# Kernel optimization log

Measured on AMD Instinct MI355X. Metric: run time of the kernel, lower is better.

## Reference

```python
import jax, jax.numpy as jnp
from jax import lax

D_MODEL = 1024
BATCH = 8
SEQ = 8192
DEPTH = 4
DEC_BATCH = 16
DEC_SEQ = 64

CHUNK = 64
N_MIXERS = 2
N_HGRN_LAYERS = (DEPTH + N_MIXERS - 1) // N_MIXERS
N_GLA_LAYERS = DEPTH // N_MIXERS
HGRN_HEAD_DIM = 128
HGRN_HEADS = D_MODEL // HGRN_HEAD_DIM
HGRN_WIDTH = HGRN_HEADS * HGRN_HEAD_DIM
GLA_HEADS = 4
GLA_KEY_DIM = D_MODEL // (2 * GLA_HEADS)
GLA_VAL_DIM = D_MODEL // GLA_HEADS
GLA_GATE_RANK = 16
GLA_TAU = 16.0
MEM_TOKENS = 256
MEM_HEADS = 4
MEM_HEAD_DIM = 128
MEM_WIDTH = MEM_HEADS * MEM_HEAD_DIM
D_FF = 2816
ALPHA = (2.0 * DEPTH) ** 0.25
BETA = (8.0 * DEPTH) ** -0.25
LN_EPS = 1e-5
RMS_EPS = 1e-6
GATE_CLAMP = 1.0 - 1e-6
HGRN_SPLITS = (HGRN_WIDTH, 2 * HGRN_WIDTH, 3 * HGRN_WIDTH, 4 * HGRN_WIDTH)
HGRN_IN = 4 * HGRN_WIDTH + MEM_WIDTH
HGRN_MIX_WIDTH = HGRN_WIDTH + MEM_WIDTH
GLA_QK = GLA_HEADS * GLA_KEY_DIM
GLA_V = GLA_HEADS * GLA_VAL_DIM
GLA_SPLITS = (GLA_QK, 2 * GLA_QK, 2 * GLA_QK + GLA_V, 2 * GLA_QK + 2 * GLA_V, 2 * GLA_QK + 2 * GLA_V + GLA_GATE_RANK)
GLA_IN = 2 * GLA_QK + 2 * GLA_V + GLA_GATE_RANK + MEM_WIDTH
GLA_MIX_WIDTH = GLA_V + MEM_WIDTH


def layer_norm(x, gain, bias):
    xf = x.astype(jnp.float32)
    mu = jnp.mean(xf, axis=-1, keepdims=True)
    var = jnp.mean(jnp.square(xf - mu), axis=-1, keepdims=True)
    return ((xf - mu) * lax.rsqrt(var + LN_EPS) * gain + bias).astype(x.dtype)


def swiglu(x, w_gate, w_up, w_down):
    return (jax.nn.silu(x @ w_gate) * (x @ w_up)) @ w_down


def gated_linear_attention(q, k, v, log_a, s0):
    B, L, H, K = q.shape
    V = v.shape[-1]
    C = min(CHUNK, L)
    N = L // C
    f32 = jnp.float32

    def chunks(t):
        return t.astype(f32).reshape(B, N, C, H, t.shape[-1]).swapaxes(0, 1)

    causal = jnp.tril(jnp.ones((C, C), dtype=bool))[None, :, :, None, None]

    def step(s, blk):
        qc, kc, vc, gc = blk
        b = jnp.cumsum(gc, axis=1)
        diff = b[:, :, None] - b[:, None]
        decay = jnp.where(causal, jnp.exp(jnp.minimum(diff, 0.0)), 0.0)
        scores = jnp.einsum('bthk,btshk,bshk->bhts', qc, decay, kc)
        o = (jnp.einsum('bhts,bshv->bthv', scores, vc)
             + jnp.einsum('bthk,bhkv->bthv', qc * jnp.exp(b), s))
        b_last = b[:, -1]
        s = (jnp.exp(b_last)[..., None] * s
             + jnp.einsum('bshk,bshv->bhkv', kc * jnp.exp(b_last[:, None] - b), vc))
        return s, o

    s_final, o = lax.scan(step, s0.astype(f32), (chunks(q), chunks(k), chunks(v), chunks(log_a)))
    return o.swapaxes(0, 1).reshape(B, L, H, V), s_final.astype(s0.dtype)


def head_rmsnorm_gate(o, gain, gate, dtype):
    B, L, H, V = o.shape
    o = o * lax.rsqrt(jnp.mean(o * o, axis=-1, keepdims=True) + RMS_EPS)
    return (o.reshape(B, L, H * V) * gain * jax.nn.silu(gate.astype(jnp.float32))).astype(dtype)


def hgrn2_mixer(x, w_in, lower_bound, norm_gain, s0):
    B, L, _ = x.shape
    q, f, i, g, xq = jnp.split(x @ w_in, HGRN_SPLITS, axis=-1)
    heads = lambda t: t.reshape(B, L, HGRN_HEADS, HGRN_HEAD_DIM)
    f32 = f.astype(jnp.float32)
    k = (1.0 - lower_bound) * jax.nn.sigmoid(-f32)
    log_f = jnp.log1p(-jnp.minimum(k, GATE_CLAMP))
    q = jax.nn.silu(q) * HGRN_HEAD_DIM ** -0.5
    o, s = gated_linear_attention(heads(q), heads(k), heads(i), heads(log_f), s0)
    return head_rmsnorm_gate(o, norm_gain, g, x.dtype), xq, s


def gla_mixer(x, w_in, w_gate2, b_gate, norm_gain, s0):
    B, L, _ = x.shape
    q, k, v, r, ga, xq = jnp.split(x @ w_in, GLA_SPLITS, axis=-1)
    heads_k = lambda t: t.reshape(B, L, GLA_HEADS, GLA_KEY_DIM)
    log_a = jax.nn.log_sigmoid((ga @ w_gate2 + b_gate).astype(jnp.float32)) / GLA_TAU
    o, s = gated_linear_attention(heads_k(q) * GLA_KEY_DIM ** -0.5, heads_k(k),
                                  v.reshape(B, L, GLA_HEADS, GLA_VAL_DIM), heads_k(log_a), s0)
    return head_rmsnorm_gate(o, norm_gain, r, x.dtype), xq, s


def memory_attention(xq, mem_k, mem_v):
    B, L, _ = xq.shape
    q = xq.reshape(B, L, MEM_HEADS, MEM_HEAD_DIM)
    s = jnp.einsum('blhd,bmhd->bhlm', q, mem_k).astype(jnp.float32) * MEM_HEAD_DIM ** -0.5
    p = jax.nn.softmax(s, axis=-1).astype(mem_v.dtype)
    return jnp.einsum('bhlm,bmhd->blhd', p, mem_v).reshape(B, L, MEM_WIDTH)


def run_trunk(x, mem_k, mem_v, s_hgrn, s_gla, ffn_w_gate, ffn_w_up, ffn_w_down, ln_gain, ln_bias,
              hgrn_w_in, hgrn_lb_logits, hgrn_norm, hgrn_w_out,
              gla_w_in, gla_w_gate2, gla_b_gate, gla_norm, gla_w_out):
    sm = jax.nn.softmax(hgrn_lb_logits.astype(jnp.float32), axis=0)
    lower_bounds = jnp.cumsum(sm, axis=0) - sm[0]
    new_h, new_g = [], []
    for layer in range(DEPTH):
        x = layer_norm(ALPHA * x + 0.5 * swiglu(x, ffn_w_gate[layer, 0], ffn_w_up[layer, 0], ffn_w_down[layer, 0]),
                       ln_gain[layer, 0], ln_bias[layer, 0])
        j = layer // N_MIXERS
        if layer % N_MIXERS == 0:
            mix, xq, s = hgrn2_mixer(x, hgrn_w_in[j], lower_bounds[j], hgrn_norm[j], s_hgrn[j])
            w_out = hgrn_w_out[j]
            new_h.append(s)
        else:
            mix, xq, s = gla_mixer(x, gla_w_in[j], gla_w_gate2[j], gla_b_gate[j], gla_norm[j], s_gla[j])
            w_out = gla_w_out[j]
            new_g.append(s)
        xo = memory_attention(xq, mem_k[layer], mem_v[layer])
        x = layer_norm(ALPHA * x + jnp.concatenate([mix, xo], axis=-1) @ w_out,
                       ln_gain[layer, 1], ln_bias[layer, 1])
        x = layer_norm(ALPHA * x + 0.5 * swiglu(x, ffn_w_gate[layer, 1], ffn_w_up[layer, 1], ffn_w_down[layer, 1]),
                       ln_gain[layer, 2], ln_bias[layer, 2])
    return x, jnp.stack(new_h), jnp.stack(new_g)


def setup_inputs(seed: int = 0) -> dict:
    key = jax.random.key(seed)
    ks = jax.random.split(key, 26)
    nrm = lambda k, shape, scale: jax.random.normal(k, shape, jnp.float32) * scale
    d = D_MODEL
    hgrn_col_scale = jnp.concatenate([jnp.ones((2 * HGRN_WIDTH,)), BETA * jnp.ones((HGRN_WIDTH,)),
                                      jnp.ones((HGRN_WIDTH + MEM_WIDTH,))])
    gla_col_scale = jnp.concatenate([jnp.ones((2 * GLA_QK,)), BETA * jnp.ones((GLA_V,)),
                                     jnp.ones((GLA_V + GLA_GATE_RANK + MEM_WIDTH,))])
    return {
        'x_prompt': nrm(ks[0], (BATCH, SEQ, d), 1.0),
        'x_sample': nrm(ks[1], (DEC_BATCH, DEC_SEQ, d), 1.0),
        'mem_prompt': nrm(ks[2], (BATCH, MEM_TOKENS, d), 1.0),
        'cache_mem_k': nrm(ks[3], (DEPTH, DEC_BATCH, MEM_TOKENS, MEM_HEADS, MEM_HEAD_DIM), 1.0),
        'cache_mem_v': nrm(ks[4], (DEPTH, DEC_BATCH, MEM_TOKENS, MEM_HEADS, MEM_HEAD_DIM), BETA),
        'state_hgrn': nrm(ks[5], (N_HGRN_LAYERS, DEC_BATCH, HGRN_HEADS, HGRN_HEAD_DIM, HGRN_HEAD_DIM), 0.5),
        'state_gla': nrm(ks[6], (N_GLA_LAYERS, DEC_BATCH, GLA_HEADS, GLA_KEY_DIM, GLA_VAL_DIM), 1.0),
        'ffn_w_gate': nrm(ks[7], (DEPTH, 2, d, D_FF), d ** -0.5),
        'ffn_w_up': nrm(ks[8], (DEPTH, 2, d, D_FF), d ** -0.5),
        'ffn_w_down': nrm(ks[9], (DEPTH, 2, D_FF, d), BETA * D_FF ** -0.5),
        'ln_gain': 1.0 + nrm(ks[10], (DEPTH, 3, d), 0.02),
        'ln_bias': nrm(ks[11], (DEPTH, 3, d), 0.02),
        'hgrn_w_in': nrm(ks[12], (N_HGRN_LAYERS, d, HGRN_IN), d ** -0.5) * hgrn_col_scale,
        'hgrn_lb_logits': nrm(ks[13], (N_HGRN_LAYERS, HGRN_WIDTH), 0.5),
        'hgrn_norm': 1.0 + nrm(ks[14], (N_HGRN_LAYERS, HGRN_WIDTH), 0.02),
        'hgrn_w_out': nrm(ks[15], (N_HGRN_LAYERS, HGRN_MIX_WIDTH, d), BETA * HGRN_MIX_WIDTH ** -0.5),
        'gla_w_in': nrm(ks[16], (N_GLA_LAYERS, d, GLA_IN), d ** -0.5) * gla_col_scale,
        'gla_w_gate2': nrm(ks[17], (N_GLA_LAYERS, GLA_GATE_RANK, GLA_QK), GLA_GATE_RANK ** -0.5),
        'gla_b_gate': nrm(ks[18], (N_GLA_LAYERS, GLA_QK), 0.1),
        'gla_norm': 1.0 + nrm(ks[19], (N_GLA_LAYERS, GLA_V), 0.02),
        'gla_w_out': nrm(ks[20], (N_GLA_LAYERS, GLA_MIX_WIDTH, d), BETA * GLA_MIX_WIDTH ** -0.5),
        'mem_w_k': nrm(ks[21], (DEPTH, d, MEM_WIDTH), d ** -0.5),
        'mem_w_v': nrm(ks[22], (DEPTH, d, MEM_WIDTH), BETA * d ** -0.5),
    }


def reference(x_prompt, x_sample, mem_prompt, cache_mem_k, cache_mem_v, state_hgrn, state_gla,
              ffn_w_gate, ffn_w_up, ffn_w_down, ln_gain, ln_bias,
              hgrn_w_in, hgrn_lb_logits, hgrn_norm, hgrn_w_out,
              gla_w_in, gla_w_gate2, gla_b_gate, gla_norm, gla_w_out, mem_w_k, mem_w_v):
    weights = (ffn_w_gate, ffn_w_up, ffn_w_down, ln_gain, ln_bias,
               hgrn_w_in, hgrn_lb_logits, hgrn_norm, hgrn_w_out,
               gla_w_in, gla_w_gate2, gla_b_gate, gla_norm, gla_w_out)
    b = x_prompt.shape[0]
    mem_k_prompt = jnp.einsum('bmd,ldc->lbmc', mem_prompt, mem_w_k).reshape(DEPTH, b, MEM_TOKENS, MEM_HEADS, MEM_HEAD_DIM)
    mem_v_prompt = jnp.einsum('bmd,ldc->lbmc', mem_prompt, mem_w_v).reshape(DEPTH, b, MEM_TOKENS, MEM_HEADS, MEM_HEAD_DIM)
    zeros_h = jnp.zeros((N_HGRN_LAYERS, b, HGRN_HEADS, HGRN_HEAD_DIM, HGRN_HEAD_DIM), x_prompt.dtype)
    zeros_g = jnp.zeros((N_GLA_LAYERS, b, GLA_HEADS, GLA_KEY_DIM, GLA_VAL_DIM), x_prompt.dtype)
    y_prompt, state_hgrn_prompt, state_gla_prompt = run_trunk(
        x_prompt, mem_k_prompt, mem_v_prompt, zeros_h, zeros_g, *weights)
    y_sample, state_hgrn_sample, state_gla_sample = run_trunk(
        x_sample, cache_mem_k, cache_mem_v, state_hgrn, state_gla, *weights)
    return (y_prompt, y_sample, state_hgrn_prompt, state_gla_prompt, mem_k_prompt, mem_v_prompt,
            state_hgrn_sample, state_gla_sample)
```

## Files before the change

kernel.hip:

```cpp
#include <hip/hip_runtime.h>
#include <hip/hip_cooperative_groups.h>
#include <cstdio>
namespace cg = cooperative_groups;

#ifndef ONE_LAUNCH
#define ONE_LAUNCH 1
#endif

#define LAS __attribute__((address_space(3)))
typedef unsigned short bf16_t;
typedef short bf16x8 __attribute__((ext_vector_type(8)));
typedef float f32x4 __attribute__((ext_vector_type(4)));
typedef float f32x2 __attribute__((ext_vector_type(2)));
typedef unsigned u32x4 __attribute__((ext_vector_type(4)));
typedef unsigned u32x2 __attribute__((ext_vector_type(2)));
typedef __bf16 nbf2 __attribute__((ext_vector_type(2)));

constexpr int D = 1024, MP = 65536, MS = 1024, MROWS = MP + MS, FF = 2816;
constexpr int HG_LD = 4608, GL_LD = 4096;
constexpr float ALPHA = 1.6817928305074292f;
constexpr int NTHR = 512;
constexpr int LDS_BYTES = 144 * 1024;
constexpr int LDS_ST_OFF = 143360;
constexpr int NCHUNK = MROWS / 64;
// ... 46 lines not shown
#define MFMA16(a, b, c) __builtin_amdgcn_mfma_f32_16x16x32_bf16((a), (b), (c), 0, 0, 0)

constexpr int BM = 256, BK = 64, HALF = 128, HTB = HALF * BK * 2, NXCD = 8, WGM = 8;
__device__ __forceinline__ int lds_byte(int r, int c) { const int st = (r >> 4) * 2 + (c >> 5), rr = r & 15, cc = c & 31, ob = rr * 64 + cc * 2; return st * 1024 + (ob ^ (((ob >> 9) & 1) << 5)); }
__device__ __forceinline__ void stage_rc(int b, int& R, int& C) { const int st = b / 1024, sb = b % 1024, swz = sb ^ (((sb >> 9) & 1) << 5); R = (st >> 1) * 16 + swz / 64; C = (st & 1) * 32 + (swz % 64) / 2; }
__device__ __forceinline__ int perm32(int rho) { const int n = rho >> 4, i = rho & 15; return 8 * (i >> 2) + 4 * n + (i & 3); }

struct Unit { int pm, pn; };
struct StaticOrder {
    int nM, nN, nwg, G, c;
    __device__ __forceinline__ void init(int M, int N, int G_, int c_) { nM = M / BM; nN = N / BM; nwg = nM * nN; G = G_; c = c_; }
    __device__ __forceinline__ bool next(int i, Unit& u) const {
        const long L = (long)i * G + c; if (L >= nwg) return false;
        int wgid = (int)L; { const int q = nwg / NXCD, r = nwg % NXCD, xcd = wgid % NXCD, off = wgid / NXCD; wgid = (xcd < r ? xcd * (q + 1) : r * (q + 1) + (xcd - r) * q) + off; }
        const int nig = WGM * nN, gid = wgid / nig, fm = gid * WGM, gsz = (nM - fm) < WGM ? (nM - fm) : WGM;
        u.pm = fm + ((wgid % nig) % gsz); u.pn = (wgid % nig) / gsz; return true;
    }
};

enum { EPI_SWIGLU = 0, EPI_BF16 = 1, EPI_RES = 2, EPI_MEMKV = 3 };
struct Epi { int mode; bf16_t* ob; int ldo; float* xf; float scale; float* mk_out; float* mv_out; bf16_t* mkb; bf16_t* mvb;
             const float* st_in; const float* v1; const float* v2; float* st_out; bf16_t* ybf; };
__device__ __forceinline__ void row_mu_rstd(const LAS float* XS, bool has, int rl, float& mu, float& rstd) {
    if (has) { const f32x2 q = *(const LAS f32x2*)(XS + 2 * rl); mu = q.x * (1.0f / 1024.0f); rstd = 1.0f / sqrtf(fmaxf(q.y * (1.0f / 1024.0f) - mu * mu, 0.f) + 1e-5f); }
    else { mu = 0.f; rstd = 1.0f; }
}

template <int MODE> __device__ __forceinline__ void gemm_epilogue(const f32x4 (&acc)[2][2][4][2], const Unit& u, int wr, int wc, int fr, int fq, const Epi& E, LAS unsigned char* lds) {
    const int row0 = u.pm * BM + wr * 64 + fr;
    const LAS float* XS = (const LAS float*)(lds + LDS_X); const bool has = (E.st_in != nullptr); const int rl0 = wr * 64 + fr;
    if constexpr (MODE == EPI_SWIGLU) {
        const int col0 = u.pn * 128 + wc * 32 + 8 * fq;
        const int cl = wc * 32 + 8 * fq;
        f32x4 c1g[2], c2g[2], c1u[2], c2u[2];
#pragma unroll
        for (int n = 0; n < 2; ++n) {
            if (has) { c1g[n] = *(const LAS f32x4*)(XS + 512 + cl + 4 * n); c2g[n] = *(const LAS f32x4*)(XS + 768 + cl + 4 * n); c1u[n] = *(const LAS f32x4*)(XS + 512 + cl + 128 + 4 * n); c2u[n] = *(const LAS f32x4*)(XS + 768 + cl + 128 + 4 * n); }
            else { c1g[n] = c2g[n] = c1u[n] = c2u[n] = (f32x4){0.f, 0.f, 0.f, 0.f}; }
        }
#pragma unroll
        for (int ai = 0; ai < 2; ++ai)
#pragma unroll
            for (int m = 0; m < 4; ++m) {
                const int row = row0 + ai * HALF + m * 16;
                float mu, rstd; row_mu_rstd(XS, has, rl0 + ai * HALF + m * 16, mu, rstd);
                bf16_t* rowp = E.ob + (size_t)row * E.ldo + col0;
                float h[8];
#pragma unroll
                for (int n = 0; n < 2; ++n)
#pragma unroll
                    for (int j = 0; j < 4; ++j) { const float g = rstd * (acc[ai][0][m][n][j] - mu * c1g[n][j]) + c2g[n][j], up = rstd * (acc[ai][1][m][n][j] - mu * c1u[n][j]) + c2u[n][j];
                        h[n * 4 + j] = g * up * __builtin_amdgcn_rcpf(1.0f + __expf(-g)); }
                u32x4 w; w.x = pk2(h[0], h[1]); w.y = pk2(h[2], h[3]); w.z = pk2(h[4], h[5]); w.w = pk2(h[6], h[7]);
                *(u32x4*)rowp = w;
            }
    } else if constexpr (MODE == EPI_BF16) {
        const int col0 = u.pn * BM + wc * 32 + 8 * fq, cl = wc * 32 + 8 * fq;
        f32x4 c1[2][2], c2[2][2];
#pragma unroll
        for (int bj = 0; bj < 2; ++bj)
#pragma unroll
            for (int n = 0; n < 2; ++n) { c1[bj][n] = *(const LAS f32x4*)(XS + 512 + cl + bj * HALF + 4 * n); c2[bj][n] = *(const LAS f32x4*)(XS + 768 + cl + bj * HALF + 4 * n); }
#pragma unroll
        for (int ai = 0; ai < 2; ++ai)
#pragma unroll
            for (int m = 0; m < 4; ++m) {
                const int row = row0 + ai * HALF + m * 16;
                float mu, rstd; row_mu_rstd(XS, has, rl0 + ai * HALF + m * 16, mu, rstd);
// ... 40 lines not shown
        }
    } else {
        const int colt = u.pn * BM; const int l = colt >> 10, kv = (colt >> 9) & 1, cc0 = (colt & 511) + wc * 32 + 4 * fq;
        float* of = (kv ? E.mv_out : E.mk_out) + (size_t)l * 2048 * 512;
        bf16_t* ob = (kv ? E.mvb : E.mkb) + (size_t)l * 2048 * 512;
#pragma unroll
        for (int ai = 0; ai < 2; ++ai)
#pragma unroll
            for (int m = 0; m < 4; ++m) {
                const size_t ro = (size_t)(row0 + ai * HALF + m * 16) * 512 + cc0;
#pragma unroll
                for (int bj = 0; bj < 2; ++bj)
#pragma unroll
                    for (int n = 0; n < 2; ++n) { const f32x4 v = acc[ai][bj][m][n]; *(f32x4*)(of + ro + bj * HALF + n * 16) = v; u32x2 w; w.x = pk2(v[0], v[1]); w.y = pk2(v[2], v[3]); *(u32x2*)(ob + ro + bj * HALF + n * 16) = w; }
            }
    }
}

template <int MODE> __device__ __forceinline__ void gemm_phase(LAS unsigned char* lds, const bf16_t* Ag, int lda, const bf16_t* Btg, int M, int N, int K, const Epi& E) {
    int tid_ = threadIdx.x; asm volatile("" : "+v"(tid_));
    const int tid = tid_, wid = __builtin_amdgcn_readfirstlane(tid >> 6), lane = tid & 63, wr = wid >> 2, wc = wid & 3, fr = lane & 15, fq = lane >> 4;
    const int nt = K / BK;
    constexpr bool PERM = (MODE == EPI_SWIGLU || MODE == EPI_BF16);
    StaticOrder S; S.init(M, N, (int)gridDim.x, lbid());
    unsigned voffA[2], voffB[2];
#pragma unroll
    for (int i = 0; i < 2; ++i) { int R, C; stage_rc(tid * 16 + i * 8192, R, C); const int Rb = PERM ? ((R & ~31) + perm32(R & 31)) : R;
        voffA[i] = (unsigned)(R * lda + C) * 2u; voffB[i] = (unsigned)(Rb * K + C) * 2u; }
    const size_t kstep = (size_t)(BK * 2);
    const size_t hstepA = (size_t)HALF * lda * 2, hstepB = (size_t)HALF * K * 2;
    const size_t tstepA = 2 * hstepA, tstepB = 2 * hstepB;
    const unsigned ldsw = (unsigned)wid * 1024u;
    const int aoff = lds_byte(wr * 64 + fr, fq * 8), boff = lds_byte(wc * 32 + fr, fq * 8);
#define PG8_SA(b, h) (((b) * 2 + (h)) * HTB)
#define PG8_SB(b, h) ((4 + (b) * 2 + (h)) * HTB)
#define PG8_STAGE(bufoff, gbase, voff) do { _Pragma("unroll") for (int _i = 0; _i < 2; ++_i) \
        __builtin_amdgcn_global_load_lds((const unsigned*)((const char*)(gbase) + (voff)[_i]), (LAS unsigned*)(lds + (bufoff) + ldsw + _i * 8192), 16, 0, 0); } while (0)
#define PG8_LDA(dst, b, h) do { _Pragma("unroll") for (int m = 0; m < 4; ++m) _Pragma("unroll") for (int k = 0; k < 2; ++k) dst[m][k] = *(const LAS bf16x8*)(lds + PG8_SA(b, h) + aoff + m * 2048 + k * 1024); } while (0)
#define PG8_LDB(dst, b, h) do { _Pragma("unroll") for (int n = 0; n < 2; ++n) _Pragma("unroll") for (int k = 0; k < 2; ++k) dst[n][k] = *(const LAS bf16x8*)(lds + PG8_SB(b, h) + boff + n * 2048 + k * 1024); } while (0)
#define PG8_MMA(ai, bj, At, Bt) do { __builtin_amdgcn_s_setprio(1); _Pragma("unroll") for (int m = 0; m < 4; ++m) _Pragma("unroll") for (int n = 0; n < 2; ++n) _Pragma("unroll") for (int k = 0; k < 2; ++k) \
        acc[ai][bj][m][n] = __builtin_amdgcn_mfma_f32_16x16x32_bf16(Bt[n][k], At[m][k], acc[ai][bj][m][n], 0, 0, 0); __builtin_amdgcn_s_setprio(0); } while (0)
#define PG8_WAIT_V(n) asm volatile("s_waitcnt vmcnt(" #n ")" ::: "memory")
#define PG8_WAIT_L(n) asm volatile("s_waitcnt lgkmcnt(" #n ")" ::: "memory")
#define PG8_BAR __builtin_amdgcn_s_barrier()
#define PG8_SCHED __builtin_amdgcn_sched_barrier(0)
    Unit cur, nxt; int ui = 0;
    if (!S.next(0, cur)) return;
// ... 200 lines not shown
    for (int row = lbid() * 8 + wv; row < MROWS; row += gridDim.x * 8) {
        bf16_t* pr = proj + (size_t)row * ld;
#pragma unroll
        for (int hh = 0; hh < 2; ++hh) {
            const u32x4 ov = *(const u32x4*)(pr + ocol + hh * 512 + 8 * lane), gv = *(const u32x4*)(pr + gcol + hh * 512 + 8 * lane);
            float o[8], g[8];
#pragma unroll
            for (int i = 0; i < 4; ++i) { o[2 * i] = bflo(ov[i]); o[2 * i + 1] = bfhi(ov[i]); g[2 * i] = bflo(gv[i]); g[2 * i + 1] = bfhi(gv[i]); }
            float s = 0.f;
#pragma unroll
            for (int i = 0; i < 8; ++i) s += o[i] * o[i];
            s += __shfl_xor(s, 1); s += __shfl_xor(s, 2); s += __shfl_xor(s, 4); s += __shfl_xor(s, 8);
            if (lanes_per_head == 32) s += __shfl_xor(s, 16);
            const float rs = 1.0f / sqrtf(s * invn + 1e-6f);
            float r[8];
#pragma unroll
            for (int i = 0; i < 8; ++i) r[i] = o[i] * rs * gn[hh][i] * g[i] * sigmoidf_(g[i]);
            u32x4 w; w.x = pk2(r[0], r[1]); w.y = pk2(r[2], r[3]); w.z = pk2(r[4], r[5]); w.w = pk2(r[6], r[7]);
            *(u32x4*)(pr + ocol + hh * 512 + 8 * lane) = w;
        }
    }
}

constexpr int MP_G = 0, MP_T = 32768, MP_KTT = 34816, MP_END = MP_KTT + 128 * 72 * 2;
static_assert(MP_END <= 131072, "prepass LDS");

__device__ __forceinline__ void mixprep_loop(LAS unsigned char* lds, bf16_t* proj, int ld, int qcol, int kcol, int gcol, int gla, const float* lb0, const float* lb1, int lbj, const float* bgate,
                                             bf16_t* ktb_h, int nh, float* vec_h, int ci0, int cstep) {
    int tid_ = threadIdx.x; asm volatile("" : "+v"(tid_));
    const int tid = tid_;
    LAS float* G = (LAS float*)(lds + MP_G); LAS float* T = (LAS float*)(lds + MP_T); LAS bf16_t* KTT = (LAS bf16_t*)(lds + MP_KTT);
    const int t0 = tid >> 4, cv = tid & 15, c8 = cv * 8;
    float cA[8], cB[8];
#pragma unroll
    for (int i = 0; i < 8; ++i) {
        if (gla) { cA[i] = bgate[c8 + i]; cB[i] = 0.f; }
        else { float lb = 0.f; if (lbj == 1) lb = sigmoidf_(lb1[c8 + i] - lb0[c8 + i]); cA[i] = lb; cB[i] = 1.0f - lb; }
    }
    const float qscale = 0.08838834764831845f;
    u32x4 rq[2], rk[2], rg[2];
    rg[0] = rg[1] = (u32x4){0u, 0u, 0u, 0u};
    auto issue_loads = [&](int ci) {
        const bf16_t* base = proj + (size_t)ci * 64 * ld;
#pragma unroll
        for (int rr = 0; rr < 2; ++rr) { const bf16_t* rp = base + (size_t)(t0 + 32 * rr) * ld + c8; rq[rr] = *(const u32x4*)(rp + qcol); rk[rr] = *(const u32x4*)(rp + kcol); if (gla) rg[rr] = *(const u32x4*)(rp + gcol); }
    };
    if (ci0 < NCHUNK) issue_loads(ci0);
    for (int ci = ci0; ci < NCHUNK; ci += cstep) {
        bf16_t* base = proj + (size_t)ci * 64 * ld;
        float qv[2][8], kv[2][8];
#pragma unroll
        for (int rr = 0; rr < 2; ++rr) {
            float gvv[8];
#pragma unroll
// ... 23 lines not shown
        __syncthreads();
        {
            float tA[8], tB[8], tC[8], bmid[8], blast[8];
            { const f32x4 x0 = *(const LAS f32x4*)(T + c8), x1 = *(const LAS f32x4*)(T + c8 + 4), y0 = *(const LAS f32x4*)(T + 128 + c8), y1 = *(const LAS f32x4*)(T + 128 + c8 + 4),
                  z0 = *(const LAS f32x4*)(T + 256 + c8), z1 = *(const LAS f32x4*)(T + 256 + c8 + 4);
              const f32x4 m0 = *(const LAS f32x4*)(G + 31 * 128 + c8), m1 = *(const LAS f32x4*)(G + 31 * 128 + c8 + 4), l0 = *(const LAS f32x4*)(G + 63 * 128 + c8), l1 = *(const LAS f32x4*)(G + 63 * 128 + c8 + 4);
#pragma unroll
              for (int i = 0; i < 4; ++i) { tA[i] = x0[i]; tA[4 + i] = x1[i]; tB[i] = x0[i] + y0[i]; tB[4 + i] = x1[i] + y1[i]; tC[i] = tB[i] + z0[i]; tC[4 + i] = tB[4 + i] + z1[i];
                  bmid[i] = m0[i] + tA[i]; bmid[4 + i] = m1[i] + tA[4 + i]; blast[i] = l0[i] + tC[i]; blast[4 + i] = l1[i] + tC[4 + i]; } }
#pragma unroll
            for (int rr = 0; rr < 2; ++rr) {
                const int t = t0 + 32 * rr, sg = t >> 4;
                const f32x4 g0 = *(const LAS f32x4*)(G + t * 128 + c8), g1 = *(const LAS f32x4*)(G + t * 128 + c8 + 4);
                float qt[8], kt[8];
#pragma unroll
                for (int i = 0; i < 8; ++i) {
                    const float off = sg == 0 ? 0.f : (sg == 1 ? tA[i] : (sg == 2 ? tB[i] : tC[i]));
                    const float b = (i < 4 ? g0[i & 3] : g1[i & 3]) + off;
                    qt[i] = qv[rr][i] * __expf(fminf(b - bmid[i], 80.f));
                    kt[i] = kv[rr][i] * __expf(fminf(bmid[i] - b, 80.f));
                }
                bf16_t* rp = base + (size_t)t * ld + c8;
                u32x4 w;
                w.x = pk2(qt[0], qt[1]); w.y = pk2(qt[2], qt[3]); w.z = pk2(qt[4], qt[5]); w.w = pk2(qt[6], qt[7]); *(u32x4*)(rp + qcol) = w;
                w.x = pk2(kt[0], kt[1]); w.y = pk2(kt[2], kt[3]); w.z = pk2(kt[4], kt[5]); w.w = pk2(kt[6], kt[7]); *(u32x4*)(rp + kcol) = w;
#pragma unroll
                for (int i = 0; i < 4; ++i) { KTT[(c8 + 2 * i) * 72 + t] = (bf16_t)(w[i] & 0xffffu); KTT[(c8 + 2 * i + 1) * 72 + t] = (bf16_t)(w[i] >> 16); }
            }
            if (t0 == 0) {
                float* em = vec_h + (size_t)ci * 1024; float* el = em + (size_t)NCHUNK * 1024; float* elm = el + (size_t)NCHUNK * 1024;
                f32x4 v0, v1;
#pragma unroll
                for (int i = 0; i < 4; ++i) { v0[i] = __expf(bmid[i]); v1[i] = __expf(bmid[4 + i]); }
                *(f32x4*)(em + c8) = v0; *(f32x4*)(em + c8 + 4) = v1;
#pragma unroll
                for (int i = 0; i < 4; ++i) { v0[i] = __expf(blast[i]); v1[i] = __expf(blast[4 + i]); }
                *(f32x4*)(el + c8) = v0; *(f32x4*)(el + c8 + 4) = v1;
#pragma unroll
                for (int i = 0; i < 4; ++i) { v0[i] = __expf(blast[i] - bmid[i]); v1[i] = __expf(blast[4 + i] - bmid[4 + i]); }
                *(f32x4*)(elm + c8) = v0; *(f32x4*)(elm + c8 + 4) = v1;
            }
        }
        __syncthreads();
        { const int k = tid >> 2, j = tid & 3; bf16_t* ktb = ktb_h + (size_t)ci * nh * 8192;
          const u32x4 w0 = *(const LAS u32x4*)(KTT + k * 72 + 16 * j), w1 = *(const LAS u32x4*)(KTT + k * 72 + 16 * j + 8);
          *(u32x4*)(ktb + k * 64 + 16 * j) = w0; *(u32x4*)(ktb + k * 64 + 16 * j + 8) = w1; }
    }
    __syncthreads();
}

constexpr int MX_QT = 0, MX_KT = MX_QT + 17408, MX_KTT = MX_KT + 17408, MX_VT = MX_KTT + 18432, MX_PP = MX_VT + 4608, MX_ST = MX_PP + 9216, MX_END = MX_ST + 8704;
static_assert(MX_END <= 131072, "mixer LDS");

struct ChainArgs {
    bf16_t* proj; int ld; size_t row0; int nchunks;
    int qcol, kcol, vcol;
    const bf16_t* ktb;
    size_t ktb_stride;
    const float* em; const float* el; const float* elm; int vec_stride;
    const float* s0; float* sout; int sstride;
};

__device__ __forceinline__ void mixer_chain(LAS unsigned char* lds, const ChainArgs& a) {
    int tid_ = threadIdx.x; asm volatile("" : "+v"(tid_));
    const int tid = tid_, wid = __builtin_amdgcn_readfirstlane(tid >> 6), lane = tid & 63, fr = lane & 15, fq = lane >> 4;
    LAS bf16_t* QT = (LAS bf16_t*)(lds + MX_QT); LAS bf16_t* KT = (LAS bf16_t*)(lds + MX_KT); LAS bf16_t* KTT = (LAS bf16_t*)(lds + MX_KTT);
    LAS bf16_t* VT = (LAS bf16_t*)(lds + MX_VT); LAS bf16_t* PP = (LAS bf16_t*)(lds + MX_PP); LAS bf16_t* ST = (LAS bf16_t*)(lds + MX_ST);
    const int t0 = tid >> 4, c8 = (tid & 15) * 8;
    f32x4 Sacc[2];
#pragma unroll
    for (int vi = 0; vi < 2; ++vi)
#pragma unroll
        for (int j = 0; j < 4; ++j) Sacc[vi][j] = a.s0 ? a.s0[(size_t)(16 * wid + 4 * fq + j) * a.sstride + 16 * vi + fr] : 0.f;
    u32x4 rq[2], rk[2], rkt[2], rv; f32x4 vem, vel, velm;
    rv = (u32x4){0u, 0u, 0u, 0u};
    auto issue_loads = [&](int c) {
        const bf16_t* base = a.proj + (a.row0 + (size_t)c * 64) * a.ld;
#pragma unroll
        for (int rr = 0; rr < 2; ++rr) { const bf16_t* rp = base + (size_t)(t0 + 32 * rr) * a.ld + c8; rq[rr] = *(const u32x4*)(rp + a.qcol); rk[rr] = *(const u32x4*)(rp + a.kcol); }
        const bf16_t* kp = a.ktb + (size_t)c * a.ktb_stride + (tid >> 2) * 64 + 16 * (tid & 3);
        rkt[0] = *(const u32x4*)kp; rkt[1] = *(const u32x4*)(kp + 8);
        if (tid < 256) rv = *(const u32x4*)(base + (size_t)(tid >> 2) * a.ld + a.vcol + 8 * (tid & 3));
        const size_t vo = (size_t)c * a.vec_stride + 16 * wid + 4 * fq;
        vem = *(const f32x4*)(a.em + vo); vel = *(const f32x4*)(a.el + vo); velm = *(const f32x4*)(a.elm + vo);
    };
    issue_loads(0);
    for (int c = 0; c < a.nchunks; ++c) {
#pragma unroll
        for (int rr = 0; rr < 2; ++rr) { *(LAS u32x4*)(QT + (t0 + 32 * rr) * 136 + c8) = rq[rr]; *(LAS u32x4*)(KT + (t0 + 32 * rr) * 136 + c8) = rk[rr]; }
        { LAS bf16_t* kp = KTT + (tid >> 2) * 72 + 16 * (tid & 3); *(LAS u32x4*)kp = rkt[0]; *(LAS u32x4*)(kp + 8) = rkt[1]; }
        if (tid < 256) { const int tv = tid >> 2, v8 = (tid & 3) * 8;
#pragma unroll
            for (int i = 0; i < 8; ++i) VT[(v8 + i) * 72 + tv] = (bf16_t)((i & 1) ? (rv[i >> 1] >> 16) : (rv[i >> 1] & 0xffffu)); }
#pragma unroll
        for (int vi = 0; vi < 2; ++vi) { u32x2 w; w.x = pk2(Sacc[vi][0] * vem[0], Sacc[vi][1] * vem[1]); w.y = pk2(Sacc[vi][2] * vem[2], Sacc[vi][3] * vem[3]); *(LAS u32x2*)(ST + (16 * vi + fr) * 136 + 16 * wid + 4 * fq) = w; }
        const f32x4 cel = vel, celm = velm;
        if (c + 1 < a.nchunks) issue_loads(c + 1);
        __syncthreads();
        { const int ti = wid >> 1;
#pragma unroll
          for (int sh = 0; sh < 2; ++sh) { const int si = 2 * (wid & 1) + sh; f32x4 pa = {0.f, 0.f, 0.f, 0.f};
              if (si <= ti) {
#pragma unroll
                  for (int kk = 0; kk < 4; ++kk) { const bf16x8 A = *(const LAS bf16x8*)(KT + (16 * si + fr) * 136 + 32 * kk + 8 * fq), B = *(const LAS bf16x8*)(QT + (16 * ti + fr) * 136 + 32 * kk + 8 * fq); pa = MFMA16(A, B, pa); }
                  if (si == ti) {
#pragma unroll
                      for (int j = 0; j < 4; ++j) if (4 * fq + j > fr) pa[j] = 0.f; }
              }
              u32x2 w; w.x = pk2(pa[0], pa[1]); w.y = pk2(pa[2], pa[3]); *(LAS u32x2*)(PP + (16 * ti + fr) * 72 + 16 * si + 4 * fq) = w; } }
        __syncthreads();
        { const int ti = wid >> 1, vi = wid & 1; f32x4 o = {0.f, 0.f, 0.f, 0.f};
#pragma unroll
          for (int kk = 0; kk < 2; ++kk) { const bf16x8 A = *(const LAS bf16x8*)(VT + (16 * vi + fr) * 72 + 32 * kk + 8 * fq), B = *(const LAS bf16x8*)(PP + (16 * ti + fr) * 72 + 32 * kk + 8 * fq); o = MFMA16(A, B, o); }
#pragma unroll
          for (int kk = 0; kk < 4; ++kk) { const bf16x8 A = *(const LAS bf16x8*)(ST + (16 * vi + fr) * 136 + 32 * kk + 8 * fq), B = *(const LAS bf16x8*)(QT + (16 * ti + fr) * 136 + 32 * kk + 8 * fq); o = MFMA16(A, B, o); }
          u32x2 w; w.x = pk2(o[0], o[1]); w.y = pk2(o[2], o[3]);
          *(u32x2*)(a.proj + (a.row0 + (size_t)c * 64 + 16 * ti + fr) * a.ld + a.vcol + 16 * vi + 4 * fq) = w; }
#pragma unroll
        for (int vi = 0; vi < 2; ++vi) { f32x4 u = {0.f, 0.f, 0.f, 0.f};
#pragma unroll
            for (int kk = 0; kk < 2; ++kk) { const bf16x8 A = *(const LAS bf16x8*)(KTT + (16 * wid + fr) * 72 + 32 * kk + 8 * fq), B = *(const LAS bf16x8*)(VT + (16 * vi + fr) * 72 + 32 * kk + 8 * fq); u = MFMA16(A, B, u); }
            Sacc[vi] = Sacc[vi] * cel + u * celm; }
        __syncthreads();
    }
#pragma unroll
    for (int vi = 0; vi < 2; ++vi)
#pragma unroll
        for (int j = 0; j < 4; ++j) a.sout[(size_t)(16 * wid + 4 * fq + j) * a.sstride + 16 * vi + fr] = Sacc[vi][j];
}

constexpr int AT_PITCH = 264, AT_KOFF = 128 * AT_PITCH * 2, AT_KP = 136;
static_assert(AT_KOFF + 256 * AT_KP * 2 <= LDS_ST_OFF, "attention LDS");
__device__ __forceinline__ void mem_attn(LAS unsigned char* lds, const bf16_t* Kb, const bf16_t* Vb, bf16_t* Q, int ld, int nrows) {
    int tid_ = threadIdx.x; asm volatile("" : "+v"(tid_));
    const int tid = tid_, wid = __builtin_amdgcn_readfirstlane(tid >> 6), lane = tid & 63, fr = lane & 15, fq = lane >> 4;
    LAS bf16_t* VT = (LAS bf16_t*)lds;
    LAS bf16_t* KS = (LAS bf16_t*)(lds + AT_KOFF);
#pragma unroll
    for (int it = 0; it < 8; ++it) { const int idx = tid + NTHR * it, key = idx >> 4, v8 = (idx & 15) * 8; const u32x4 v = *(const u32x4*)(Vb + (size_t)key * 512 + v8), kx = *(const u32x4*)(Kb + (size_t)key * 512 + v8);
        *(LAS u32x4*)(KS + key * AT_KP + v8) = kx;
#pragma unroll
        for (int i = 0; i < 8; ++i) VT[(v8 + i) * AT_PITCH + key] = (bf16_t)((i & 1) ? (v[i >> 1] >> 16) : (v[i >> 1] & 0xffffu)); }
    __syncthreads();
    const float sc = 0.08838834764831845f;
    for (int q0 = wid * 16; q0 < nrows; q0 += 128) {
        bf16x8 Qf0, Qf1, Qf2, Qf3;
        { const bf16_t* qp = Q + (size_t)(q0 + fr) * ld + 8 * fq; Qf0 = *(const bf16x8*)(qp); Qf1 = *(const bf16x8*)(qp + 32); Qf2 = *(const bf16x8*)(qp + 64); Qf3 = *(const bf16x8*)(qp + 96); }
        f32x4 s[16];
#pragma unroll
        for (int a = 0; a < 16; ++a) {
            const LAS bf16_t* kp = KS + (16 * a + fr) * AT_KP + 8 * fq;
// ... 140 lines not shown
        } else {
            XB_SPIN(xb_ld(&bar[XB_XGEN(b.x)]) == gen, bar);
            __builtin_amdgcn_fence(__ATOMIC_ACQUIRE, "agent");
            asm volatile("s_waitcnt vmcnt(0)" ::: "memory");
        }
    }
    __syncthreads();
}

constexpr int PPL = 9;
constexpr int NPHASE = 2 + 4 * PPL + 1;
#define WSB(off) ((bf16_t*)(p.ws + (off)))
#define STATS(li) ((float*)(p.ws + WS_STATS) + (size_t)(li) * MROWS * 2)
__global__ void __launch_bounds__(NTHR, 2) trunk_fwd(Params p) {
    extern __shared__ __attribute__((aligned(16))) unsigned char lds_raw[];
    LAS unsigned char* lds = (LAS unsigned char*)lds_raw;
    if (p.ph_hi - p.ph_lo > 1) {
        if (threadIdx.x < 4) ((LAS unsigned*)(lds + LDS_ST_OFF))[threadIdx.x] = 0u;
        __syncthreads();
        (void)xcd_barrier_post((unsigned*)(p.ws + WS_BAR), (volatile LAS unsigned*)(lds + LDS_ST_OFF));
    }
    for (int ph = p.ph_lo; ph < p.ph_hi; ++ph) {
        if (ph == 0) prep_phase(lds, p);
        else if (ph == 1) { Epi E{EPI_MEMKV, nullptr, 0, nullptr, 0.f, p.out + O_MK, p.out + O_MV, WSB(WS_MKB), WSB(WS_MVB), nullptr, nullptr, nullptr, nullptr, nullptr};
            gemm_phase<EPI_MEMKV>(lds, WSB(WS_MEMP), 1024, WSB(WS_MEMW), 2048, 4096, 1024, E); }
        else if (ph == NPHASE - 1) ln_phase(p.out + O_Y, nullptr, p.in[10] + 11 * 1024, p.in[11] + 11 * 1024);
        else {
            const int layer = (ph - 2) / PPL, s = (ph - 2) % PPL, gla = layer & 1, j = layer >> 1;
            if (s == 0 || s == 7) {
                const int lf = layer * 2 + (s == 7), li = (s == 7) ? 3 * layer + 1 : 3 * layer - 1;
                const float* cv = (const float*)(p.ws + WS_CV_WGU) + (size_t)lf * 2 * 5632;
                Epi E{EPI_SWIGLU, WSB(WS_PROJ), FF, nullptr, 0.f, nullptr, nullptr, nullptr, nullptr, li >= 0 ? STATS(li) : nullptr, cv, cv + 5632, nullptr, nullptr};
                gemm_phase<EPI_SWIGLU>(lds, WSB(WS_XN), 1024, WSB(WS_WGU) + (size_t)lf * 5632 * 1024, MROWS, 5632, 1024, E); }
            else if (s == 1 || s == 8) {
                const int lf = layer * 2 + (s == 8), li_in = (s == 8) ? 3 * layer + 1 : 3 * layer - 1, li_out = (s == 8) ? 3 * layer + 2 : 3 * layer;
                Epi E{EPI_RES, nullptr, 0, p.out + O_Y, 0.5f, nullptr, nullptr, nullptr, nullptr, li_in >= 0 ? STATS(li_in) : nullptr,
                      li_in >= 0 ? p.in[10] + li_in * 1024 : nullptr, li_in >= 0 ? p.in[11] + li_in * 1024 : nullptr, STATS(li_out), WSB(WS_XN)};
                gemm_phase<EPI_RES>(lds, WSB(WS_PROJ), FF, WSB(WS_WD) + (size_t)lf * 1024 * FF, MROWS, 1024, FF, E); }
            else if (s == 2) {
                const int li = 3 * layer;
                const float* cv = gla ? (const float*)(p.ws + WS_CV_GWIN) + (size_t)j * 2 * 4096 : (const float*)(p.ws + WS_CV_HWIN) + (size_t)j * 2 * 4608;
                Epi E{EPI_BF16, WSB(WS_PROJ), gla ? GL_LD : HG_LD, nullptr, 0.f, nullptr, nullptr, nullptr, nullptr, STATS(li), cv, cv + (gla ? 4096 : 4608), nullptr, nullptr};
                if (gla) gemm_phase<EPI_BF16>(lds, WSB(WS_XN), 1024, WSB(WS_GWIN) + (size_t)j * 4096 * 1024, MROWS, 4096, 1024, E);
                else gemm_phase<EPI_BF16>(lds, WSB(WS_XN), 1024, WSB(WS_HWIN) + (size_t)j * 4608 * 1024, MROWS, 4608, 1024, E); }
            else if (s == 3) mixprep_phase(lds, p, layer);
            else if (s == 4) chain_phase(lds, p, layer);
            else if (s == 5) { if (gla) headnorm_phase(WSB(WS_PROJ), GL_LD, 2560, 1536, 32, p.in[19] + j * 1024); else headnorm_phase(WSB(WS_PROJ), HG_LD, 3072, 2048, 16, p.in[14] + j * 1024); }
            else if (s == 6) {
                const int li_in = 3 * layer;
                Epi E{EPI_RES, nullptr, 0, p.out + O_Y, 1.0f, nullptr, nullptr, nullptr, nullptr, STATS(li_in), p.in[10] + li_in * 1024, p.in[11] + li_in * 1024, STATS(li_in + 1), WSB(WS_XN)};
                gemm_phase<EPI_RES>(lds, WSB(WS_PROJ) + (gla ? 2560 : 3072), gla ? GL_LD : HG_LD, WSB(WS_WOUT) + (size_t)layer * 1024 * 1536, MROWS, 1024, 1536, E); }
        }
        if (ph + 1 < p.ph_hi) {
            if (ph == 0) cg::this_grid().sync();
            else { XcdBarrier bar; bar.bar = (unsigned*)(p.ws + WS_BAR); bar.x = xb_xcc_id(); bar.st = (volatile LAS unsigned*)(lds + LDS_ST_OFF); xcd_barrier(bar); }
        }
    }
}
#undef WSB
#undef STATS

extern "C" void kernel_launch(void* const* d_in, const int* in_sizes, int n_in, void* d_out, int out_size, void* d_ws, size_t ws_size, hipStream_t stream) {
    static int grid = 0;
    if (grid == 0) {
        if (n_in != 23 || ws_size < WS_END) { fprintf(stderr, "kernel_launch: need 23 inputs and %zu bytes of workspace; got %d, %zu\n", (size_t)WS_END, n_in, ws_size); grid = -1; return; }
        if (hipFuncSetAttribute((const void*)trunk_fwd, hipFuncAttributeMaxDynamicSharedMemorySize, LDS_BYTES) != hipSuccess) { fprintf(stderr, "kernel_launch: hipFuncSetAttribute failed\n"); grid = -1; return; }
        int dev = 0, cus = 0, per_cu = 0;
        (void)hipGetDevice(&dev); (void)hipDeviceGetAttribute(&cus, hipDeviceAttributeMultiprocessorCount, dev);
        (void)hipOccupancyMaxActiveBlocksPerMultiprocessor(&per_cu, (const void*)trunk_fwd, NTHR, LDS_BYTES);
        if (per_cu < 1) { fprintf(stderr, "kernel_launch: occupancy query says %d blocks per CU\n", per_cu); per_cu = 1; }
        (void)hipGetLastError();
        grid = cus;
    }
    if (grid < 0) return;
    Params p{};
    for (int i = 0; i < 23; ++i) p.in[i] = (const float*)d_in[i];
// ... 16 lines not shown
```

Before: 16.72 ms.

## Double-buffer mixer chain, precompute causal QK in prepass, fold memory-KV GEMM into first FFN phase

The mixer chain now double-buffers its LDS tiles and register loads so that the global loads and LDS fill for chunk c+1 overlap the compute of chunk c, and it drops one barrier per chunk. The masked intra-chunk QK^T product moves into the mixprep prepass and is written into the K columns of the projection buffer, which the chain then loads as P. The standalone memory K/V GEMM phase and its barrier are removed, and that work runs right after the first SwiGLU GEMM with a rotated workgroup order to fill idle CUs. Smaller edits use the hardware rsq for LayerNorm rstd and hoist the per-row mu/rstd loads out of the SwiGLU epilogue. The risks are more LDS in use, overwriting the K columns, and a heavier first FFN phase.

```diff
diff --git a/kernel.hip b/kernel.hip
--- a/kernel.hip
+++ b/kernel.hip
@@ -92,7 +92,7 @@
 struct Epi { int mode; bf16_t* ob; int ldo; float* xf; float scale; float* mk_out; float* mv_out; bf16_t* mkb; bf16_t* mvb;
              const float* st_in; const float* v1; const float* v2; float* st_out; bf16_t* ybf; };
 __device__ __forceinline__ void row_mu_rstd(const LAS float* XS, bool has, int rl, float& mu, float& rstd) {
-    if (has) { const f32x2 q = *(const LAS f32x2*)(XS + 2 * rl); mu = q.x * (1.0f / 1024.0f); rstd = 1.0f / sqrtf(fmaxf(q.y * (1.0f / 1024.0f) - mu * mu, 0.f) + 1e-5f); }
+    if (has) { const f32x2 q = *(const LAS f32x2*)(XS + 2 * rl); mu = q.x * (1.0f / 1024.0f); rstd = __builtin_amdgcn_rsqf(fmaxf(q.y * (1.0f / 1024.0f) - mu * mu, 0.f) + 1e-5f); }
     else { mu = 0.f; rstd = 1.0f; }
 }
 
@@ -108,12 +108,17 @@
             if (has) { c1g[n] = *(const LAS f32x4*)(XS + 512 + cl + 4 * n); c2g[n] = *(const LAS f32x4*)(XS + 768 + cl + 4 * n); c1u[n] = *(const LAS f32x4*)(XS + 512 + cl + 128 + 4 * n); c2u[n] = *(const LAS f32x4*)(XS + 768 + cl + 128 + 4 * n); }
             else { c1g[n] = c2g[n] = c1u[n] = c2u[n] = (f32x4){0.f, 0.f, 0.f, 0.f}; }
         }
+        float mus[2][4], rstds[2][4];
+#pragma unroll
+        for (int ai = 0; ai < 2; ++ai)
+#pragma unroll
+            for (int m = 0; m < 4; ++m) row_mu_rstd(XS, has, rl0 + ai * HALF + m * 16, mus[ai][m], rstds[ai][m]);
 #pragma unroll
         for (int ai = 0; ai < 2; ++ai)
 #pragma unroll
             for (int m = 0; m < 4; ++m) {
                 const int row = row0 + ai * HALF + m * 16;
-                float mu, rstd; row_mu_rstd(XS, has, rl0 + ai * HALF + m * 16, mu, rstd);
+                const float mu = mus[ai][m], rstd = rstds[ai][m];
                 bf16_t* rowp = E.ob + (size_t)row * E.ldo + col0;
                 float h[8];
 #pragma unroll
@@ -200,7 +205,7 @@
     const int tid = tid_, wid = __builtin_amdgcn_readfirstlane(tid >> 6), lane = tid & 63, wr = wid >> 2, wc = wid & 3, fr = lane & 15, fq = lane >> 4;
     const int nt = K / BK;
     constexpr bool PERM = (MODE == EPI_SWIGLU || MODE == EPI_BF16);
-    StaticOrder S; S.init(M, N, (int)gridDim.x, lbid());
+    StaticOrder S; { const int G_ = (int)gridDim.x; int c_ = lbid(); if (MODE == EPI_MEMKV) c_ = (c_ + G_ / 2) % G_; S.init(M, N, G_, c_); }
     unsigned voffA[2], voffB[2];
 #pragma unroll
     for (int i = 0; i < 2; ++i) { int R, C; stage_rc(tid * 16 + i * 8192, R, C); const int Rb = PERM ? ((R & ~31) + perm32(R & 31)) : R;
@@ -447,14 +452,15 @@
     }
 }
 
-constexpr int MP_G = 0, MP_T = 32768, MP_KTT = 34816, MP_END = MP_KTT + 128 * 72 * 2;
+constexpr int MP_G = 0, MP_T = 32768, MP_KTT = 34816, MP_QT = MP_KTT + 128 * 72 * 2, MP_KT = MP_QT + 64 * 136 * 2, MP_END = MP_KT + 64 * 136 * 2;
 static_assert(MP_END <= 131072, "prepass LDS");
 
 __device__ __forceinline__ void mixprep_loop(LAS unsigned char* lds, bf16_t* proj, int ld, int qcol, int kcol, int gcol, int gla, const float* lb0, const float* lb1, int lbj, const float* bgate,
                                              bf16_t* ktb_h, int nh, float* vec_h, int ci0, int cstep) {
     int tid_ = threadIdx.x; asm volatile("" : "+v"(tid_));
-    const int tid = tid_;
+    const int tid = tid_, wid = __builtin_amdgcn_readfirstlane(tid >> 6), lane = tid & 63, fr = lane & 15, fq = lane >> 4;
     LAS float* G = (LAS float*)(lds + MP_G); LAS float* T = (LAS float*)(lds + MP_T); LAS bf16_t* KTT = (LAS bf16_t*)(lds + MP_KTT);
+    LAS bf16_t* QT = (LAS bf16_t*)(lds + MP_QT); LAS bf16_t* KT = (LAS bf16_t*)(lds + MP_KT);
     const int t0 = tid >> 4, cv = tid & 15, c8 = cv * 8;
     float cA[8], cB[8];
 #pragma unroll
@@ -524,8 +530,8 @@
                 }
                 bf16_t* rp = base + (size_t)t * ld + c8;
                 u32x4 w;
-                w.x = pk2(qt[0], qt[1]); w.y = pk2(qt[2], qt[3]); w.z = pk2(qt[4], qt[5]); w.w = pk2(qt[6], qt[7]); *(u32x4*)(rp + qcol) = w;
-                w.x = pk2(kt[0], kt[1]); w.y = pk2(kt[2], kt[3]); w.z = pk2(kt[4], kt[5]); w.w = pk2(kt[6], kt[7]); *(u32x4*)(rp + kcol) = w;
+                w.x = pk2(qt[0], qt[1]); w.y = pk2(qt[2], qt[3]); w.z = pk2(qt[4], qt[5]); w.w = pk2(qt[6], qt[7]); *(u32x4*)(rp + qcol) = w; *(LAS u32x4*)(QT + t * 136 + c8) = w;
+                w.x = pk2(kt[0], kt[1]); w.y = pk2(kt[2], kt[3]); w.z = pk2(kt[4], kt[5]); w.w = pk2(kt[6], kt[7]); *(LAS u32x4*)(KT + t * 136 + c8) = w;
 #pragma unroll
                 for (int i = 0; i < 4; ++i) { KTT[(c8 + 2 * i) * 72 + t] = (bf16_t)(w[i] & 0xffffu); KTT[(c8 + 2 * i + 1) * 72 + t] = (bf16_t)(w[i] >> 16); }
             }
@@ -547,12 +553,23 @@
         { const int k = tid >> 2, j = tid & 3; bf16_t* ktb = ktb_h + (size_t)ci * nh * 8192;
           const u32x4 w0 = *(const LAS u32x4*)(KTT + k * 72 + 16 * j), w1 = *(const LAS u32x4*)(KTT + k * 72 + 16 * j + 8);
           *(u32x4*)(ktb + k * 64 + 16 * j) = w0; *(u32x4*)(ktb + k * 64 + 16 * j + 8) = w1; }
+        { const int ti = wid >> 1;
+#pragma unroll
+          for (int sh = 0; sh < 2; ++sh) { const int si = 2 * (wid & 1) + sh; f32x4 pa = {0.f, 0.f, 0.f, 0.f};
+              if (si <= ti) {
+#pragma unroll
+                  for (int kk = 0; kk < 4; ++kk) { const bf16x8 A = *(const LAS bf16x8*)(KT + (16 * si + fr) * 136 + 32 * kk + 8 * fq), B = *(const LAS bf16x8*)(QT + (16 * ti + fr) * 136 + 32 * kk + 8 * fq); pa = MFMA16(A, B, pa); }
+                  if (si == ti) {
+#pragma unroll
+                      for (int j = 0; j < 4; ++j) if (4 * fq + j > fr) pa[j] = 0.f; }
+              }
+              u32x2 w; w.x = pk2(pa[0], pa[1]); w.y = pk2(pa[2], pa[3]); *(u32x2*)(base + (size_t)(16 * ti + fr) * ld + kcol + 16 * si + 4 * fq) = w; } }
     }
     __syncthreads();
 }
 
-constexpr int MX_QT = 0, MX_KT = MX_QT + 17408, MX_KTT = MX_KT + 17408, MX_VT = MX_KTT + 18432, MX_PP = MX_VT + 4608, MX_ST = MX_PP + 9216, MX_END = MX_ST + 8704;
-static_assert(MX_END <= 131072, "mixer LDS");
+constexpr int MXB = 49664, MXB_QT = 0, MXB_KTT = 17408, MXB_VT = 35840, MXB_PP = 40448, MX_ST = 2 * MXB, MX_END = MX_ST + 2 * 8704;
+static_assert(MX_END <= LDS_ST_OFF, "mixer LDS");
 
 struct ChainArgs {
     bf16_t* proj; int ld; size_t row0; int nchunks;
@@ -566,51 +583,44 @@
 __device__ __forceinline__ void mixer_chain(LAS unsigned char* lds, const ChainArgs& a) {
     int tid_ = threadIdx.x; asm volatile("" : "+v"(tid_));
     const int tid = tid_, wid = __builtin_amdgcn_readfirstlane(tid >> 6), lane = tid & 63, fr = lane & 15, fq = lane >> 4;
-    LAS bf16_t* QT = (LAS bf16_t*)(lds + MX_QT); LAS bf16_t* KT = (LAS bf16_t*)(lds + MX_KT); LAS bf16_t* KTT = (LAS bf16_t*)(lds + MX_KTT);
-    LAS bf16_t* VT = (LAS bf16_t*)(lds + MX_VT); LAS bf16_t* PP = (LAS bf16_t*)(lds + MX_PP); LAS bf16_t* ST = (LAS bf16_t*)(lds + MX_ST);
     const int t0 = tid >> 4, c8 = (tid & 15) * 8;
     f32x4 Sacc[2];
 #pragma unroll
     for (int vi = 0; vi < 2; ++vi)
 #pragma unroll
         for (int j = 0; j < 4; ++j) Sacc[vi][j] = a.s0 ? a.s0[(size_t)(16 * wid + 4 * fq + j) * a.sstride + 16 * vi + fr] : 0.f;
-    u32x4 rq[2], rk[2], rkt[2], rv; f32x4 vem, vel, velm;
-    rv = (u32x4){0u, 0u, 0u, 0u};
-    auto issue_loads = [&](int c) {
+    struct Regs { u32x4 rq[2], rkt[2], rp, rv; f32x4 vem, vel, velm; };
+    Regs R0, R1;
+    R0.rv = (u32x4){0u, 0u, 0u, 0u}; R1.rv = (u32x4){0u, 0u, 0u, 0u};
+    auto issue_loads = [&](Regs& R, int c) {
         const bf16_t* base = a.proj + (a.row0 + (size_t)c * 64) * a.ld;
 #pragma unroll
-        for (int rr = 0; rr < 2; ++rr) { const bf16_t* rp = base + (size_t)(t0 + 32 * rr) * a.ld + c8; rq[rr] = *(const u32x4*)(rp + a.qcol); rk[rr] = *(const u32x4*)(rp + a.kcol); }
+        for (int rr = 0; rr < 2; ++rr) R.rq[rr] = *(const u32x4*)(base + (size_t)(t0 + 32 * rr) * a.ld + c8 + a.qcol);
+        R.rp = *(const u32x4*)(base + (size_t)(tid >> 3) * a.ld + a.kcol + 8 * (tid & 7));
         const bf16_t* kp = a.ktb + (size_t)c * a.ktb_stride + (tid >> 2) * 64 + 16 * (tid & 3);
-        rkt[0] = *(const u32x4*)kp; rkt[1] = *(const u32x4*)(kp + 8);
-        if (tid < 256) rv = *(const u32x4*)(base + (size_t)(tid >> 2) * a.ld + a.vcol + 8 * (tid & 3));
+        R.rkt[0] = *(const u32x4*)kp; R.rkt[1] = *(const u32x4*)(kp + 8);
+        if (tid < 256) R.rv = *(const u32x4*)(base + (size_t)(tid >> 2) * a.ld + a.vcol + 8 * (tid & 3));
         const size_t vo = (size_t)c * a.vec_stride + 16 * wid + 4 * fq;
-        vem = *(const f32x4*)(a.em + vo); vel = *(const f32x4*)(a.el + vo); velm = *(const f32x4*)(a.elm + vo);
+        R.vem = *(const f32x4*)(a.em + vo); R.vel = *(const f32x4*)(a.el + vo); R.velm = *(const f32x4*)(a.elm + vo);
     };
-    issue_loads(0);
-    for (int c = 0; c < a.nchunks; ++c) {
-#pragma unroll
-        for (int rr = 0; rr < 2; ++rr) { *(LAS u32x4*)(QT + (t0 + 32 * rr) * 136 + c8) = rq[rr]; *(LAS u32x4*)(KT + (t0 + 32 * rr) * 136 + c8) = rk[rr]; }
-        { LAS bf16_t* kp = KTT + (tid >> 2) * 72 + 16 * (tid & 3); *(LAS u32x4*)kp = rkt[0]; *(LAS u32x4*)(kp + 8) = rkt[1]; }
+    f32x4 cel, celm;
+    auto fill = [&](int b, const Regs& R) {
+        LAS bf16_t* QT = (LAS bf16_t*)(lds + b * MXB + MXB_QT); LAS bf16_t* KTT = (LAS bf16_t*)(lds + b * MXB + MXB_KTT);
+        LAS bf16_t* VT = (LAS bf16_t*)(lds + b * MXB + MXB_VT); LAS bf16_t* PP = (LAS bf16_t*)(lds + b * MXB + MXB_PP); LAS bf16_t* ST = (LAS bf16_t*)(lds + MX_ST + b * 8704);
+#pragma unroll
+        for (int rr = 0; rr < 2; ++rr) *(LAS u32x4*)(QT + (t0 + 32 * rr) * 136 + c8) = R.rq[rr];
+        *(LAS u32x4*)(PP + (tid >> 3) * 72 + 8 * (tid & 7)) = R.rp;
+        { LAS bf16_t* kp = KTT + (tid >> 2) * 72 + 16 * (tid & 3); *(LAS u32x4*)kp = R.rkt[0]; *(LAS u32x4*)(kp + 8) = R.rkt[1]; }
         if (tid < 256) { const int tv = tid >> 2, v8 = (tid & 3) * 8;
 #pragma unroll
-            for (int i = 0; i < 8; ++i) VT[(v8 + i) * 72 + tv] = (bf16_t)((i & 1) ? (rv[i >> 1] >> 16) : (rv[i >> 1] & 0xffffu)); }
-#pragma unroll
-        for (int vi = 0; vi < 2; ++vi) { u32x2 w; w.x = pk2(Sacc[vi][0] * vem[0], Sacc[vi][1] * vem[1]); w.y = pk2(Sacc[vi][2] * vem[2], Sacc[vi][3] * vem[3]); *(LAS u32x2*)(ST + (16 * vi + fr) * 136 + 16 * wid + 4 * fq) = w; }
-        const f32x4 cel = vel, celm = velm;
-        if (c + 1 < a.nchunks) issue_loads(c + 1);
-        __syncthreads();
-        { const int ti = wid >> 1;
-#pragma unroll
-          for (int sh = 0; sh < 2; ++sh) { const int si = 2 * (wid & 1) + sh; f32x4 pa = {0.f, 0.f, 0.f, 0.f};
-              if (si <= ti) {
-#pragma unroll
-                  for (int kk = 0; kk < 4; ++kk) { const bf16x8 A = *(const LAS bf16x8*)(KT + (16 * si + fr) * 136 + 32 * kk + 8 * fq), B = *(const LAS bf16x8*)(QT + (16 * ti + fr) * 136 + 32 * kk + 8 * fq); pa = MFMA16(A, B, pa); }
-                  if (si == ti) {
-#pragma unroll
-                      for (int j = 0; j < 4; ++j) if (4 * fq + j > fr) pa[j] = 0.f; }
-              }
-              u32x2 w; w.x = pk2(pa[0], pa[1]); w.y = pk2(pa[2], pa[3]); *(LAS u32x2*)(PP + (16 * ti + fr) * 72 + 16 * si + 4 * fq) = w; } }
-        __syncthreads();
+            for (int i = 0; i < 8; ++i) VT[(v8 + i) * 72 + tv] = (bf16_t)((i & 1) ? (R.rv[i >> 1] >> 16) : (R.rv[i >> 1] & 0xffffu)); }
+#pragma unroll
+        for (int vi = 0; vi < 2; ++vi) { u32x2 w; w.x = pk2(Sacc[vi][0] * R.vem[0], Sacc[vi][1] * R.vem[1]); w.y = pk2(Sacc[vi][2] * R.vem[2], Sacc[vi][3] * R.vem[3]); *(LAS u32x2*)(ST + (16 * vi + fr) * 136 + 16 * wid + 4 * fq) = w; }
+        cel = R.vel; celm = R.velm;
+    };
+    auto compute = [&](int b, int c) {
+        const LAS bf16_t* QT = (const LAS bf16_t*)(lds + b * MXB + MXB_QT); const LAS bf16_t* KTT = (const LAS bf16_t*)(lds + b * MXB + MXB_KTT);
+        const LAS bf16_t* VT = (const LAS bf16_t*)(lds + b * MXB + MXB_VT); const LAS bf16_t* PP = (const LAS bf16_t*)(lds + b * MXB + MXB_PP); const LAS bf16_t* ST = (const LAS bf16_t*)(lds + MX_ST + b * 8704);
         { const int ti = wid >> 1, vi = wid & 1; f32x4 o = {0.f, 0.f, 0.f, 0.f};
 #pragma unroll
           for (int kk = 0; kk < 2; ++kk) { const bf16x8 A = *(const LAS bf16x8*)(VT + (16 * vi + fr) * 72 + 32 * kk + 8 * fq), B = *(const LAS bf16x8*)(PP + (16 * ti + fr) * 72 + 32 * kk + 8 * fq); o = MFMA16(A, B, o); }
@@ -623,12 +633,27 @@
 #pragma unroll
             for (int kk = 0; kk < 2; ++kk) { const bf16x8 A = *(const LAS bf16x8*)(KTT + (16 * wid + fr) * 72 + 32 * kk + 8 * fq), B = *(const LAS bf16x8*)(VT + (16 * vi + fr) * 72 + 32 * kk + 8 * fq); u = MFMA16(A, B, u); }
             Sacc[vi] = Sacc[vi] * cel + u * celm; }
+    };
+    const int n = a.nchunks;
+    issue_loads(R0, 0);
+    if (n > 1) issue_loads(R1, 1);
+    fill(0, R0);
+    if (n > 2) issue_loads(R0, 2);
+    for (int c = 0; c < n; c += 2) {
         __syncthreads();
+        compute(0, c);
+        if (c + 1 < n) { fill(1, R1); if (c + 3 < n) issue_loads(R1, c + 3); }
+        if (c + 1 < n) {
+            __syncthreads();
+            compute(1, c + 1);
+            if (c + 2 < n) { fill(0, R0); if (c + 4 < n) issue_loads(R0, c + 4); }
+        }
     }
 #pragma unroll
     for (int vi = 0; vi < 2; ++vi)
 #pragma unroll
         for (int j = 0; j < 4; ++j) a.sout[(size_t)(16 * wid + 4 * fq + j) * a.sstride + 16 * vi + fr] = Sacc[vi][j];
+    __syncthreads();
 }
 
 constexpr int AT_PITCH = 264, AT_KOFF = 128 * AT_PITCH * 2, AT_KP = 136;
@@ -815,7 +840,8 @@
     }
     for (int ph = p.ph_lo; ph < p.ph_hi; ++ph) {
         if (ph == 0) prep_phase(lds, p);
-        else if (ph == 1) { Epi E{EPI_MEMKV, nullptr, 0, nullptr, 0.f, p.out + O_MK, p.out + O_MV, WSB(WS_MKB), WSB(WS_MVB), nullptr, nullptr, nullptr, nullptr, nullptr};
+        else if (ph == 1) { }
+        else if (false) { Epi E{EPI_MEMKV, nullptr, 0, nullptr, 0.f, p.out + O_MK, p.out + O_MV, WSB(WS_MKB), WSB(WS_MVB), nullptr, nullptr, nullptr, nullptr, nullptr};
             gemm_phase<EPI_MEMKV>(lds, WSB(WS_MEMP), 1024, WSB(WS_MEMW), 2048, 4096, 1024, E); }
         else if (ph == NPHASE - 1) ln_phase(p.out + O_Y, nullptr, p.in[10] + 11 * 1024, p.in[11] + 11 * 1024);
         else {
@@ -824,7 +850,9 @@
                 const int lf = layer * 2 + (s == 7), li = (s == 7) ? 3 * layer + 1 : 3 * layer - 1;
                 const float* cv = (const float*)(p.ws + WS_CV_WGU) + (size_t)lf * 2 * 5632;
                 Epi E{EPI_SWIGLU, WSB(WS_PROJ), FF, nullptr, 0.f, nullptr, nullptr, nullptr, nullptr, li >= 0 ? STATS(li) : nullptr, cv, cv + 5632, nullptr, nullptr};
-                gemm_phase<EPI_SWIGLU>(lds, WSB(WS_XN), 1024, WSB(WS_WGU) + (size_t)lf * 5632 * 1024, MROWS, 5632, 1024, E); }
+                gemm_phase<EPI_SWIGLU>(lds, WSB(WS_XN), 1024, WSB(WS_WGU) + (size_t)lf * 5632 * 1024, MROWS, 5632, 1024, E);
+                if (ph == 2) { Epi Em{EPI_MEMKV, nullptr, 0, nullptr, 0.f, p.out + O_MK, p.out + O_MV, WSB(WS_MKB), WSB(WS_MVB), nullptr, nullptr, nullptr, nullptr, nullptr};
+                    gemm_phase<EPI_MEMKV>(lds, WSB(WS_MEMP), 1024, WSB(WS_MEMW), 2048, 4096, 1024, Em); } }
             else if (s == 1 || s == 8) {
                 const int lf = layer * 2 + (s == 8), li_in = (s == 8) ? 3 * layer + 1 : 3 * layer - 1, li_out = (s == 8) ? 3 * layer + 2 : 3 * layer;
                 Epi E{EPI_RES, nullptr, 0, p.out + O_Y, 0.5f, nullptr, nullptr, nullptr, nullptr, li_in >= 0 ? STATS(li_in) : nullptr,
@@ -844,7 +872,7 @@
                 Epi E{EPI_RES, nullptr, 0, p.out + O_Y, 1.0f, nullptr, nullptr, nullptr, nullptr, STATS(li_in), p.in[10] + li_in * 1024, p.in[11] + li_in * 1024, STATS(li_in + 1), WSB(WS_XN)};
                 gemm_phase<EPI_RES>(lds, WSB(WS_PROJ) + (gla ? 2560 : 3072), gla ? GL_LD : HG_LD, WSB(WS_WOUT) + (size_t)layer * 1024 * 1536, MROWS, 1024, 1536, E); }
         }
-        if (ph + 1 < p.ph_hi) {
+        if (ph + 1 < p.ph_hi && ph != 1) {
             if (ph == 0) cg::this_grid().sync();
             else { XcdBarrier bar; bar.bar = (unsigned*)(p.ws + WS_BAR); bar.x = xb_xcc_id(); bar.st = (volatile LAS unsigned*)(lds + LDS_ST_OFF); xcd_barrier(bar); }
         }
```

Result: faster. 16.32 ms (-2.4%).
